# Optimization experiments

Measured on AMD Instinct MI355X. Metric: run time of the kernel, lower is better.

The kernel has to match this reference:

```python
"""Two-layer interleaved hybrid decoder trunk (causal).

Layer i uses token mixer (i mod 2): 0 -> multi-scale retention (chunkwise recurrent form),
1 -> forgetting attention (softmax attention with cumulative log-forget-gate bias).
Every layer: macaron half-step SwiGLU, token mixer, macaron half-step SwiGLU, then a
Gemma-3n style gated per-layer input embedding. Pre-RMSNorm everywhere, one final RMSNorm.

Inputs:
  x            (BATCH, SEQ, D_MODEL)
  p            (DEPTH, BATCH, SEQ, D_PLE)
  norm_w       (DEPTH, 4, D_MODEL)           gains: ffn1, mixer, ffn2, per-layer-input gate
  ffn_w_in     (DEPTH, 2, D_MODEL, 2*D_FF)   [gate | up] for the two half FFNs
  ffn_w_out    (DEPTH, 2, D_FF, D_MODEL)
  ret_w_in     (N_RET, D_MODEL, RET_IN)      [q | k | v | g]
  ret_gn_w     (N_RET, RET_HEADS, RET_DV)
  ret_w_out    (N_RET, RET_HEADS*RET_DV, D_MODEL)
  fox_w_in     (N_FOX, D_MODEL, FOX_IN)      [q | k | v | forget logits]
  fox_b_f      (N_FOX, FOX_HEADS)
  fox_w_out    (N_FOX, D_MODEL, D_MODEL)
  ple_w_proj   (DEPTH, D_PLE, D_MODEL)
  ple_w_gate   (DEPTH, D_MODEL, D_MODEL)
  final_norm_w (D_MODEL,)
Output: (BATCH, SEQ, D_MODEL)
"""
import jax, jax.numpy as jnp
from jax import lax

D_MODEL = 1024
BATCH = 8
SEQ = 4096
DEPTH = 2

N_MIXERS = 2
N_RET = (DEPTH + 1) // 2
N_FOX = DEPTH // 2
D_PLE = 256
D_FF = 2816
EPS = 1e-6
RET_DK = 256
RET_HEADS = D_MODEL // RET_DK
RET_DV = 2 * RET_DK
RET_CHUNK = 128
ROPE_BASE = 10000.0
RET_IN = RET_HEADS * (2 * RET_DK + 2 * RET_DV)
FOX_DH = 64
FOX_HEADS = D_MODEL // FOX_DH
FOX_BLOCK = 128
FOX_IN = 3 * FOX_HEADS * FOX_DH + FOX_HEADS


def rmsnorm(x, w):
    xf = x.astype(jnp.float32)
    y = xf * lax.rsqrt(jnp.mean(xf * xf, axis=-1, keepdims=True) + EPS)
    return (y * w.astype(jnp.float32)).astype(x.dtype)


def swiglu(x, w_in, w_out):
    g, u = jnp.split(x @ w_in, 2, axis=-1)
    return (jax.nn.silu(g) * u) @ w_out


def rotary(x, pos):
    half = x.shape[-1] // 2
    inv_freq = ROPE_BASE ** (-jnp.arange(half, dtype=jnp.float32) / half)
    ang = pos[:, None] * inv_freq[None, :]
    cos = jnp.cos(ang)[None, :, None, :]
    sin = jnp.sin(ang)[None, :, None, :]
    xf = x.astype(jnp.float32)
    x1, x2 = xf[..., :half], xf[..., half:]
    return jnp.concatenate([x1 * cos - x2 * sin, x1 * sin + x2 * cos], axis=-1).astype(x.dtype)


def retention(h, w_in, gn_w, w_out):
    B, S, _ = h.shape
    H, DK, DV, C = RET_HEADS, RET_DK, RET_DV, RET_CHUNK
    NC = S // C
    q, k, v, g = jnp.split(h @ w_in, [H * DK, 2 * H * DK, 2 * H * DK + H * DV], axis=-1)
    pos = jnp.arange(S, dtype=jnp.float32)
    q = rotary(q.reshape(B, S, H, DK), pos)
    k = rotary(k.reshape(B, S, H, DK), pos) * (DK ** -0.5)
    v = v.reshape(B, S, H, DV)
    log_gamma = jnp.log1p(-jnp.exp2(-5.0 - jnp.arange(H, dtype=jnp.float32)))
    idx = jnp.arange(C, dtype=jnp.float32)
    diff = idx[:, None] - idx[None, :]
    decay_intra = jnp.where(diff[None] >= 0,
                            jnp.exp(log_gamma[:, None, None] * jnp.maximum(diff, 0.0)[None]), 0.0)
    zeta = jnp.exp(log_gamma[:, None] * (C - 1 - idx)[None, :])
    xi = jnp.exp(log_gamma[:, None] * (idx + 1)[None, :]).T
    gamma_c = jnp.exp(log_gamma * C)

    def to_chunks(t):
        return t.reshape(B, NC, C, H, t.shape[-1]).transpose(1, 0, 2, 3, 4)

    def step(state, inp):
        qc, kc, vc = inp
        qf, kf, vf = (t.astype(jnp.float32) for t in (qc, kc, vc))
        s = jnp.einsum('bqhd,bkhd->bhqk', qf, kf) * decay_intra[None]
        inner = jnp.einsum('bhqk,bkhe->bqhe', s, vf)
        cross = jnp.einsum('bqhd,bhde->bqhe', qf, state) * xi[None, :, :, None]
        new_state = gamma_c[None, :, None, None] * state + jnp.einsum('bkhd,hk,bkhe->bhde', kf, zeta, vf)
        return new_state, (inner + cross).astype(qc.dtype)

    state0 = jnp.zeros((B, H, DK, DV), jnp.float32)
    _, o = lax.scan(step, state0, (to_chunks(q), to_chunks(k), to_chunks(v)))
    o = o.transpose(1, 0, 2, 3, 4).reshape(B, S, H, DV)
    o = rmsnorm(o, gn_w)
    y = jax.nn.silu(g) * o.reshape(B, S, H * DV)
    return y @ w_out


def forgetting_attention(h, w_in, b_f, w_out):
    B, S, D = h.shape
    H, DH, Q = FOX_HEADS, FOX_DH, FOX_BLOCK
    NB = S // Q
    q, k, v, fz = jnp.split(h @ w_in, [H * DH, 2 * H * DH, 3 * H * DH], axis=-1)
    q = q.reshape(B, S, H, DH).transpose(0, 2, 1, 3)
    k = k.reshape(B, S, H, DH).transpose(0, 2, 1, 3)
    v = v.reshape(B, S, H, DH).transpose(0, 2, 1, 3)
    log_f = jax.nn.log_sigmoid(fz.astype(jnp.float32) + b_f.astype(jnp.float32))
    c = jnp.cumsum(log_f, axis=1).transpose(0, 2, 1)
    kpos = jnp.arange(S)
    scale = DH ** -0.5

    def block(i):
        start = i * Q
        qb = lax.dynamic_slice_in_dim(q, start, Q, axis=2)
        cb = lax.dynamic_slice_in_dim(c, start, Q, axis=2)
        logits = (jnp.einsum('bhqd,bhkd->bhqk', qb, k).astype(jnp.float32) * scale
                  + cb[..., None] - c[:, :, None, :])
        qpos = start + jnp.arange(Q)
        logits = jnp.where((kpos[None, :] <= qpos[:, None])[None, None], logits, -jnp.inf)
        w = jax.nn.softmax(logits, axis=-1)
        return jnp.einsum('bhqk,bhkd->bhqd', w.astype(v.dtype), v)

    o = lax.map(block, jnp.arange(NB))
    o = o.transpose(1, 0, 3, 2, 4).reshape(B, S, H * DH)
    return o @ w_out


def setup_inputs(seed: int = 0) -> dict:
    key = jax.random.key(seed)
    ks = jax.random.split(key, 14)
    f32 = jnp.float32
    nrm = lambda k, shape, fan: jax.random.normal(k, shape, f32) * (fan ** -0.5)
    return {
        "x": jax.random.normal(ks[0], (BATCH, SEQ, D_MODEL), f32),
        "p": jax.random.normal(ks[1], (DEPTH, BATCH, SEQ, D_PLE), f32),
        "norm_w": 1.0 + 0.02 * jax.random.normal(ks[2], (DEPTH, 4, D_MODEL), f32),
        "ffn_w_in": nrm(ks[3], (DEPTH, 2, D_MODEL, 2 * D_FF), D_MODEL),
        "ffn_w_out": nrm(ks[4], (DEPTH, 2, D_FF, D_MODEL), D_FF),
        "ret_w_in": nrm(ks[5], (N_RET, D_MODEL, RET_IN), D_MODEL),
        "ret_gn_w": 1.0 + 0.02 * jax.random.normal(ks[6], (N_RET, RET_HEADS, RET_DV), f32),
        "ret_w_out": nrm(ks[7], (N_RET, RET_HEADS * RET_DV, D_MODEL), RET_HEADS * RET_DV),
        "fox_w_in": nrm(ks[8], (N_FOX, D_MODEL, FOX_IN), D_MODEL),
        "fox_b_f": jax.random.uniform(ks[9], (N_FOX, FOX_HEADS), f32, 1.0, 4.0),
        "fox_w_out": nrm(ks[10], (N_FOX, D_MODEL, D_MODEL), D_MODEL),
        "ple_w_proj": nrm(ks[11], (DEPTH, D_PLE, D_MODEL), D_PLE),
        "ple_w_gate": nrm(ks[12], (DEPTH, D_MODEL, D_MODEL), D_MODEL),
        "final_norm_w": 1.0 + 0.02 * jax.random.normal(ks[13], (D_MODEL,), f32),
    }


def reference(x, p, norm_w, ffn_w_in, ffn_w_out, ret_w_in, ret_gn_w, ret_w_out,
              fox_w_in, fox_b_f, fox_w_out, ple_w_proj, ple_w_gate, final_norm_w):
    h = x
    for i in range(DEPTH):
        nw = norm_w[i]
        h = h + 0.5 * swiglu(rmsnorm(h, nw[0]), ffn_w_in[i, 0], ffn_w_out[i, 0])
        hn = rmsnorm(h, nw[1])
        j = i // N_MIXERS
        if i % N_MIXERS == 0:
            h = h + retention(hn, ret_w_in[j], ret_gn_w[j], ret_w_out[j])
        else:
            h = h + forgetting_attention(hn, fox_w_in[j], fox_b_f[j], fox_w_out[j])
        h = h + 0.5 * swiglu(rmsnorm(h, nw[2]), ffn_w_in[i, 1], ffn_w_out[i, 1])
        gate = jax.nn.sigmoid(rmsnorm(h, nw[3]) @ ple_w_gate[i])
        h = h + gate * (p[i] @ ple_w_proj[i])
    return rmsnorm(h, final_norm_w)
```

## Files before the change

### kernel.hip

```cpp
#include <hip/hip_runtime.h>
#include <hip/hip_cooperative_groups.h>
#include <cstdio>
#include <cstdint>
namespace cg = cooperative_groups;
#define GAS __attribute__((address_space(1)))
#define LAS __attribute__((address_space(3)))
namespace pg8 {
#define PG8_LAS __attribute__((address_space(3)))
typedef unsigned short bf16_t;
typedef short bf16x8 __attribute__((ext_vector_type(8)));
typedef float f32x4 __attribute__((ext_vector_type(4)));
typedef unsigned u32x4 __attribute__((ext_vector_type(4)));
constexpr int BM = 256, BK = 64, HALF = 128, HTB = HALF * BK * 2  , STAGE_BYTES = 8 * HTB, NXCD = 8, WGM = 8;

__host__ __device__ __forceinline__ int lds_byte(int r, int c) { const int st = (r >> 4) * 2 + (c >> 5), rr = r & 15, cc = c & 31, ob = rr * 64 + cc * 2; return st * 1024 + (ob ^ (((ob >> 9) & 1) << 5)); }
__host__ __device__ __forceinline__ void stage_rc(int b, int& R, int& C) { const int st = b / 1024, sb = b % 1024, swz = sb ^ (((sb >> 9) & 1) << 5); R = (st >> 1) * 16 + swz / 64; C = (st & 1) * 32 + (swz % 64) / 2; }
__host__ __device__ __forceinline__ int perm32(int rho) { const int n = rho >> 4, i = rho & 15; return 8 * (i >> 2) + 4 * n + (i & 3); }

struct Unit { int pm, pn; };
struct Gemm { const bf16_t* A; const bf16_t* Bt; int M, N, K; };

struct StaticOrder {
    int nM, nN, nwg, G, c;
    __host__ __device__ void init(int M, int N, int G_, int c_) { nM = M / BM; nN = N / BM; nwg = nM * nN; G = G_; c = c_; }
// ... 2 lines not shown
        int wgid = (int)L; { const int q = nwg / NXCD, r = nwg % NXCD, xcd = wgid % NXCD, off = wgid / NXCD; wgid = (xcd < r ? xcd * (q + 1) : r * (q + 1) + (xcd - r) * q) + off; }
        const int nig = WGM * nN, gid = wgid / nig, fm = gid * WGM, gsz = (nM - fm) < WGM ? (nM - fm) : WGM;
        u.pm = fm + ((wgid % nig) % gsz); u.pn = (wgid % nig) / gsz; return true;
    }
    __device__ __forceinline__ void a_ready(const Unit&) const {}
    __device__ __forceinline__ void done(const Unit&) const {}
};
__device__ __forceinline__ unsigned cvt_pk_bf16(float lo, float hi) { unsigned r; asm volatile("v_cvt_pk_bf16_f32 %0, %1, %2" : "=v"(r) : "v"(lo), "v"(hi)); return r; }
__device__ __forceinline__ u32x4 pack8(const f32x4 v0, const f32x4 v1) { u32x4 w; w.x = cvt_pk_bf16(v0[0], v0[1]); w.y = cvt_pk_bf16(v0[2], v0[3]); w.z = cvt_pk_bf16(v1[0], v1[1]); w.w = cvt_pk_bf16(v1[2], v1[3]); return w; }
__device__ __forceinline__ float bflo(unsigned u) { return __uint_as_float(u << 16); }
__device__ __forceinline__ float bfhi(unsigned u) { return __uint_as_float(u & 0xffff0000u); }
__device__ __forceinline__ void unpack8(const u32x4 w, f32x4& v0, f32x4& v1) { v0 = (f32x4){bflo(w.x), bfhi(w.x), bflo(w.y), bfhi(w.y)}; v1 = (f32x4){bflo(w.z), bfhi(w.z), bflo(w.w), bfhi(w.w)}; }
__device__ __forceinline__ float sigm(float x) { return __builtin_amdgcn_rcpf(1.0f + __builtin_amdgcn_exp2f(-1.4426950408889634f * x)); }
__device__ __forceinline__ f32x4 silu4(const f32x4 x) { return (f32x4){x[0] * sigm(x[0]), x[1] * sigm(x[1]), x[2] * sigm(x[2]), x[3] * sigm(x[3])}; }
__device__ __forceinline__ f32x4 sigm4(const f32x4 x) { return (f32x4){sigm(x[0]), sigm(x[1]), sigm(x[2]), sigm(x[3])}; }
__device__ __forceinline__ float rinv_of(const float* ss, int r) { return 1.0f / sqrtf(ss[r] * (1.0f / 1024.0f) + 1e-6f); }
#define EPI_ARGS const f32x4 (&acc)[2][2][4][2], const Unit& u, int wr, int wc, int fr, int fq
#define EPI_ROWS(ai, m) (u.pm * BM + (ai) * HALF + wr * 64 + (m) * 16 + fr)

struct EpiSwiglu { static constexpr bool PERM = true, AFTER_DRAIN = false; bf16_t* act; const float* ss;
    __device__ __forceinline__ void operator()(EPI_ARGS) const {
        const int col0 = u.pn * HALF + wc * 32 + 8 * fq;
#pragma unroll
        for (int ai = 0; ai < 2; ++ai)
#pragma unroll
            for (int m = 0; m < 4; ++m) { const int r = EPI_ROWS(ai, m); const float ri = rinv_of(ss, r);
                const f32x4 a0 = silu4(acc[ai][0][m][0] * ri) * (acc[ai][1][m][0] * ri), a1 = silu4(acc[ai][0][m][1] * ri) * (acc[ai][1][m][1] * ri);
                *(u32x4*)(act + (size_t)r * 2816 + col0) = pack8(a0, a1); }
    }
};
struct EpiRes { static constexpr bool PERM = true, AFTER_DRAIN = false; const float* hin; float* hout; bf16_t* hb; float* ssn; float scale;
    __device__ __forceinline__ void operator()(EPI_ARGS) const {
#pragma unroll
        for (int ai = 0; ai < 2; ++ai)
#pragma unroll
            for (int m = 0; m < 4; ++m) { const int r = EPI_ROWS(ai, m); float sq = 0.f;
#pragma unroll
                for (int bj = 0; bj < 2; ++bj) { const size_t off = (size_t)r * 1024 + u.pn * BM + bj * HALF + wc * 32 + 8 * fq;
                    const f32x4 v0 = *(const f32x4*)(hin + off) + acc[ai][bj][m][0] * scale, v1 = *(const f32x4*)(hin + off + 4) + acc[ai][bj][m][1] * scale;
                    *(f32x4*)(hout + off) = v0; *(f32x4*)(hout + off + 4) = v1; *(u32x4*)(hb + off) = pack8(v0, v1);
                    sq += (v0[0] * v0[0] + v0[1] * v0[1]) + (v0[2] * v0[2] + v0[3] * v0[3]) + (v1[0] * v1[0] + v1[1] * v1[1]) + (v1[2] * v1[2] + v1[3] * v1[3]); }
                sq += __shfl_xor(sq, 16); sq += __shfl_xor(sq, 32); if (fq == 0) atomicAdd(ssn + r, sq); }
    }
};
struct EpiPle { static constexpr bool PERM = true, AFTER_DRAIN = false; const float* hin; float* hout; bf16_t* hb; float* ssn; const float* ss; const bf16_t* pp;
    __device__ __forceinline__ void operator()(EPI_ARGS) const {
#pragma unroll
        for (int ai = 0; ai < 2; ++ai)
#pragma unroll
            for (int m = 0; m < 4; ++m) { const int r = EPI_ROWS(ai, m); const float ri = rinv_of(ss, r); float sq = 0.f;
#pragma unroll
                for (int bj = 0; bj < 2; ++bj) { const size_t off = (size_t)r * 1024 + u.pn * BM + bj * HALF + wc * 32 + 8 * fq;
                    f32x4 p0, p1; unpack8(*(const u32x4*)(pp + off), p0, p1);
                    const f32x4 v0 = *(const f32x4*)(hin + off) + sigm4(acc[ai][bj][m][0] * ri) * p0, v1 = *(const f32x4*)(hin + off + 4) + sigm4(acc[ai][bj][m][1] * ri) * p1;
                    *(f32x4*)(hout + off) = v0; *(f32x4*)(hout + off + 4) = v1; *(u32x4*)(hb + off) = pack8(v0, v1);
                    sq += (v0[0] * v0[0] + v0[1] * v0[1]) + (v0[2] * v0[2] + v0[3] * v0[3]) + (v1[0] * v1[0] + v1[1] * v1[1]) + (v1[2] * v1[2] + v1[3] * v1[3]); }
                sq += __shfl_xor(sq, 16); sq += __shfl_xor(sq, 32); if (fq == 0) atomicAdd(ssn + r, sq); }
    }
};
struct EpiPlain { static constexpr bool PERM = true, AFTER_DRAIN = false; bf16_t* O; int ldc; const float* ss; int split_cols; size_t split_stride; float scale0;
    __device__ __forceinline__ void operator()(EPI_ARGS) const {
        int colt = u.pn * BM; bf16_t* base = O; float sc = 1.f;
        if (split_cols) { const int t = colt / split_cols; base += (size_t)t * split_stride; colt -= t * split_cols; if (t == 0) sc = scale0; }
        const int col0 = colt + wc * 32 + 8 * fq;
#pragma unroll
        for (int ai = 0; ai < 2; ++ai)
#pragma unroll
            for (int m = 0; m < 4; ++m) { const int r = EPI_ROWS(ai, m); const float ri = (ss ? rinv_of(ss, r) : 1.0f) * sc;
#pragma unroll
                for (int bj = 0; bj < 2; ++bj) *(u32x4*)(base + (size_t)r * ldc + col0 + bj * HALF) = pack8(acc[ai][bj][m][0] * ri, acc[ai][bj][m][1] * ri); }
    }
};
// ... 22 lines not shown
                const f32x4 c01 = cs[0], c23 = cs[1], c45 = cs[2], c67 = cs[3];
                const f32x4 x10 = acc[ai][0][m][0] * f, x11 = acc[ai][0][m][1] * f, x20 = acc[ai][1][m][0] * f, x21 = acc[ai][1][m][1] * f;
                const f32x4 cc0 = (f32x4){c01[0], c01[2], c23[0], c23[2]}, sn0 = (f32x4){c01[1], c01[3], c23[1], c23[3]};
                const f32x4 cc1 = (f32x4){c45[0], c45[2], c67[0], c67[2]}, sn1 = (f32x4){c45[1], c45[3], c67[1], c67[3]};
                const f32x4 y10 = x10 * cc0 - x20 * sn0, y11 = x11 * cc1 - x21 * sn1, y20 = x10 * sn0 + x20 * cc0, y21 = x11 * sn1 + x21 * cc1;
                bf16_t* rowp = outp + (size_t)r * 1024 + hd * 256 + j0;
                *(u32x4*)(rowp) = pack8(y10, y11); *(u32x4*)(rowp + HALF) = pack8(y20, y21); }
    }
};
struct EpiRetGate { static constexpr bool PERM = true, AFTER_DRAIN = false; bf16_t* Y; const float* ss; const float* hss; const float* gnw;
    __device__ __forceinline__ void operator()(EPI_ARGS) const {
        const int hd = u.pn >> 1;
#pragma unroll
        for (int ai = 0; ai < 2; ++ai)
#pragma unroll
            for (int m = 0; m < 4; ++m) { const int r = EPI_ROWS(ai, m); const float ri = rinv_of(ss, r); const float hr = 1.0f / sqrtf(hss[(size_t)r * 4 + hd] * (1.0f / 512.0f) + 1e-6f);
#pragma unroll
                for (int bj = 0; bj < 2; ++bj) { const int c = u.pn * BM + bj * HALF + wc * 32 + 8 * fq; bf16_t* p = Y + (size_t)r * 2048 + c;
                    f32x4 o0, o1; unpack8(*(const u32x4*)p, o0, o1);
                    const f32x4 g0 = *(const f32x4*)(gnw + c) * hr, g1 = *(const f32x4*)(gnw + c + 4) * hr;
                    *(u32x4*)p = pack8(silu4(acc[ai][bj][m][0] * ri) * o0 * g0, silu4(acc[ai][bj][m][1] * ri) * o1 * g1); }
            }
    }
};
template <class Epi, class Sched, bool ALIGN_EPI = false, bool SP2 = false>
__device__ __forceinline__ void gemm_phase(PG8_LAS unsigned char* lds, const Gemm g, const Sched& S, const Epi& E) {
    int tid_ = threadIdx.x; asm volatile("" : "+v"(tid_));
    const int tid = tid_, wid = __builtin_amdgcn_readfirstlane(tid >> 6), lane = tid & 63, wr = wid >> 2, wc = wid & 3, fr = lane & 15, fq = lane >> 4;
    const int K = g.K, nt = K / BK;
    unsigned voffA[2], voffB[2];
#pragma unroll
// ... 417 lines not shown
    }
    __syncthreads();
}
constexpr int BATCH = 8, SEQ = 4096, DM = 1024, T = BATCH * SEQ, DFF = 2816, DPLE = 256;
constexpr int NWAVES = 8;
typedef unsigned short bf16;
typedef unsigned v4u __attribute__((ext_vector_type(4)));
typedef unsigned v2u __attribute__((ext_vector_type(2)));
typedef float f32x4 __attribute__((ext_vector_type(4)));
typedef short bf16x8 __attribute__((ext_vector_type(8)));
typedef short v4i16 __attribute__((ext_vector_type(4)));
__device__ __forceinline__ unsigned f2bf(float f) { unsigned u = __builtin_bit_cast(unsigned, f); return (u + 0x7fffu + ((u >> 16) & 1u)) >> 16; }
__device__ __forceinline__ unsigned pk2(float lo, float hi) { return f2bf(lo) | (f2bf(hi) << 16); }

constexpr size_t MiB = 1u << 20;
constexpr size_t WS_SS = 0;
constexpr size_t WS_HSS = 1280 * 1024;
constexpr size_t WS_BAR = 1856 * 1024;
constexpr size_t WS_LOGF = 2 * MiB;
constexpr size_t WS_ROPE = 4 * MiB;
constexpr size_t WS_WFFI = 8 * MiB;
constexpr size_t WS_WFFO = 52 * MiB;
constexpr size_t WS_WRIN = 74 * MiB;
constexpr size_t WS_WRG = 82 * MiB;
constexpr size_t WS_WRO = 86 * MiB;
constexpr size_t WS_WFIN = 90 * MiB;
constexpr size_t WS_WFZ = 96 * MiB;
constexpr size_t WS_WFO = 97 * MiB;
constexpr size_t WS_WPG = 99 * MiB;
constexpr size_t WS_WPP = 103 * MiB;
constexpr size_t WS_HB = 104 * MiB;
constexpr size_t WS_PB = 168 * MiB;
constexpr size_t WS_POOL = 200 * MiB;
constexpr size_t WS_END = 456 * MiB;
constexpr int LDS_BYTES = 147456, RING_BYTES = 131072;

namespace ret {
constexpr int KP = 544, VP = 144, PPI = 144;
constexpr int L_K = 0, L_V = L_K + 64 * KP, L_P = L_V + 64 * VP, L_ST = L_P + 64 * PPI, L_END = L_ST + 64 * KP;
static_assert(L_END <= RING_BYTES, "retention LDS");
#define MFMA16(a, b, c) __builtin_amdgcn_mfma_f32_16x16x32_bf16((a), (b), (c), 0, 0, 0)
__device__ __forceinline__ bf16x8 trfrag(const LAS char* p, int pitch) {
    const v4i16 lo = __builtin_amdgcn_ds_read_tr16_b64_v4i16((LAS v4i16*)p), hi = __builtin_amdgcn_ds_read_tr16_b64_v4i16((LAS v4i16*)(p + 4 * pitch));
    return (bf16x8){lo[0], lo[1], lo[2], lo[3], hi[0], hi[1], hi[2], hi[3]};
}
__device__ __forceinline__ void ret_phase(LAS char* L, const bf16* Qt, const bf16* Kt, bf16* VO, float* hss, int vcu, bool live = true) {
    int tid_ = threadIdx.x; asm volatile("" : "+v"(tid_));
    const int tid = tid_, lane = tid & 63, w = __builtin_amdgcn_readfirstlane(tid >> 6), m16 = lane & 15, g = lane >> 4, q4 = m16 >> 2, p4 = lane & 3;
    const int ib = w >> 1, half = w & 1;
// ... 38 lines not shown
            for (int s = 0; s < 8; ++s) { const bf16x8 a = *(const LAS bf16x8*)(L + L_ST + (16 * eb + m16) * KP + (32 * s + 8 * g) * 2); oa[ee] = MFMA16(a, qf[s], oa[ee]); } }
        __syncthreads();
        bf16x8 vt[2][4];
#pragma unroll
        for (int ks = 0; ks < 2; ++ks)
#pragma unroll
            for (int eb = 0; eb < 4; ++eb) vt[ks][eb] = trfrag(L + L_V + (32 * ks) * VP + (16 * eb) * 2 + troff_v, VP);
#pragma unroll
        for (int ks = 0; ks < 2; ++ks) { const bf16x8 pf = *(const LAS bf16x8*)(L + L_P + (16 * ib + m16) * PPI + (32 * ks + 8 * g) * 2);
            if (half == 0) { oa[0] = MFMA16(vt[ks][0], pf, oa[0]); oa[1] = MFMA16(vt[ks][1], pf, oa[1]); }
            else           { oa[0] = MFMA16(vt[ks][2], pf, oa[0]); oa[1] = MFMA16(vt[ks][3], pf, oa[1]); } }
        { const size_t tok = tok0 + (size_t)c * 64 + 16 * ib + m16; float sq = 0.f;
#pragma unroll
            for (int ee = 0; ee < 2; ++ee) { const f32x4 o = oa[ee]; sq += (o[0] * o[0] + o[1] * o[1]) + (o[2] * o[2] + o[3] * o[3]);
                if (live) *(v2u*)(VO + tok * 2048 + h * 512 + es * 64 + 16 * (2 * half + ee) + 4 * g) = (v2u){pk2(o[0], o[1]), pk2(o[2], o[3])}; }
            sq += __shfl_xor(sq, 16); sq += __shfl_xor(sq, 32); if (g == 0 && live) atomicAdd(hss + tok * 4 + h, sq); }
#pragma unroll
        for (int ks = 0; ks < 2; ++ks)
#pragma unroll
            for (int dd = 0; dd < 2; ++dd) { const bf16x8 kt = trfrag(L + L_K + (32 * ks) * KP + (16 * (2 * w + dd)) * 2 + troff_k, KP);
#pragma unroll
                for (int eb = 0; eb < 4; ++eb) st[dd][eb] = MFMA16(kt, vt[ks][eb], st[dd][eb]); }
#pragma unroll
        for (int dd = 0; dd < 2; ++dd)
#pragma unroll
            for (int eb = 0; eb < 4; ++eb) { st[dd][eb] = st[dd][eb] * gC; const f32x4 s = st[dd][eb];
                *(LAS v2u*)(L + L_ST + (16 * eb + m16) * KP + (16 * (2 * w + dd) + 4 * g) * 2) = (v2u){pk2(s[0], s[1]), pk2(s[2], s[3])}; }
        __syncthreads();
    }
#undef RET_LOAD
}
// ... 32 lines not shown
typedef const volatile __attribute__((address_space(4))) unsigned long long* kargp_t;
#define KARG(i) ((unsigned long long)(*((kargp_t)__builtin_amdgcn_kernarg_segment_ptr() + (i))))
#define KIN(i) ((const float*)KARG(i))
#define KOUT ((float*)KARG(14))
#define KWS ((unsigned char*)KARG(15))
#define SEAM() do { XcdBarrier b_; b_.bar = (unsigned*)(KWS + WS_BAR); b_.x = xb_xcc_id(); b_.st = (volatile LAS unsigned*)(F.lds + RING_BYTES) + 8; xcd_barrier(b_); } while (0)
#define GEMM_PHASE(EpiT, Aop, Bop, N_, K_, Eobj) do { pg8::Gemm g_{(const pg8::bf16_t*)(Aop), (const pg8::bf16_t*)(Bop), T, (N_), (K_)}; pg8::StaticOrder S_; S_.init(T, (N_), F.G, (int)blockIdx.x); \
        pg8::gemm_phase<EpiT, pg8::StaticOrder, true, true>(F.lds, g_, S_, (Eobj)); } while (0)

__device__ __forceinline__ void p0_prologue(const Frame& F) {
    unsigned char* ws = KWS;
    const float* norm_w = KIN(2);
    float* SS = (float*)(ws + WS_SS); float* HSS = (float*)(ws + WS_HSS);
    const int gw = F.vcu * NWAVES + F.wave, NGW = F.G * NWAVES, gtid = gw * 64 + F.lane, NGT = NGW * 64;
    LAS float* scr = (LAS float*)(F.lds + F.wave * 16384);
    for (int i = gtid; i < 8 * T + 4 * T; i += NGT) { if (i < 8 * T) SS[T + i] = 0.f; else HSS[i - 8 * T] = 0.f; }
    { float* ROPE = (float*)(ws + WS_ROPE);
      for (int i = gtid; i < 4096 * 128; i += NGT) { const int pos = i >> 7, j = i & 127;
        const float inv = exp2f(-(float)j * (13.287712379549449f / 128.0f)); const float ang = (float)pos * inv;
        double tr = (double)ang * 0.15915494309189535; tr -= rint(tr); const float tf = (float)tr;
        ROPE[2 * i] = __builtin_amdgcn_cosf(tf); ROPE[2 * i + 1] = __builtin_amdgcn_sinf(tf); } }
    { const float* x = KIN(0); bf16* HB = (bf16*)(ws + WS_HB);
      for (int m = gw; m < T / 2; m += NGW) {
        f32x4 v[2][4];
#pragma unroll
        for (int rr = 0; rr < 2; ++rr)
#pragma unroll
            for (int j = 0; j < 4; ++j) v[rr][j] = __builtin_nontemporal_load((const f32x4*)(x + (size_t)(m + rr * (T / 2)) * DM) + F.lane + 64 * j);
#pragma unroll
        for (int rr = 0; rr < 2; ++rr) { float s = 0.f; unsigned long long* o8 = (unsigned long long*)(HB + (size_t)(m + rr * (T / 2)) * DM) + F.lane;
#pragma unroll
            for (int j = 0; j < 4; ++j) { const f32x4 q = v[rr][j]; s += (q.x * q.x + q.y * q.y) + (q.z * q.z + q.w * q.w); o8[64 * j] = (unsigned long long)pk2(q.x, q.y) | ((unsigned long long)pk2(q.z, q.w) << 32); }
            s = wave_sum(s); if (F.lane == 0) SS[m + rr * (T / 2)] = s; } } }
    { const float* pin = KIN(1); bf16* PB = (bf16*)(ws + WS_PB);
      for (int i = gtid; i < 2 * T * DPLE / 16; i += NGT) { f32x4 v[4];
#pragma unroll
        for (int j = 0; j < 4; ++j) v[j] = __builtin_nontemporal_load((const f32x4*)pin + (size_t)j * (2 * T * DPLE / 16) + i);
#pragma unroll
        for (int j = 0; j < 4; ++j) ((unsigned long long*)PB)[(size_t)j * (2 * T * DPLE / 16) + i] = (unsigned long long)pk2(v[j].x, v[j].y) | ((unsigned long long)pk2(v[j].z, v[j].w) << 32); } }
    { const float* fox_w_in = KIN(8); bf16* WFZ = (bf16*)(ws + WS_WFZ);
      for (int i = gtid; i < 16 * 1024; i += NGT) { const int n = i >> 10, k = i & 1023; WFZ[i] = (bf16)f2bf(fox_w_in[(size_t)k * 3088 + 3072 + n] * norm_w[(4 + 1) * DM + k]); } }
#pragma unroll 1
    for (int fi = 0; fi < 4; ++fi) { const int li = fi >> 1, f = fi & 1;
        PREP(KIN(3) + (size_t)fi * DM * 2 * DFF, DM, 2 * DFF, (bf16*)(ws + WS_WFFI) + (size_t)fi * 2 * DFF * DM, 2 * DFF, 1, 0, norm_w + (li * 4 + (f ? 2 : 0)) * DM);
        PREP(KIN(4) + (size_t)fi * DFF * DM, DFF, DM, (bf16*)(ws + WS_WFFO) + (size_t)fi * DM * DFF, DM, 0, 0, (const float*)nullptr); }
    PREP(KIN(5), DM, 6144, (bf16*)(ws + WS_WRIN), 4096, 0, 0, norm_w + 1 * DM);
    PREP(KIN(5), DM, 6144, (bf16*)(ws + WS_WRG), 2048, 0, 4096, norm_w + 1 * DM);
    PREP(KIN(7), 2048, DM, (bf16*)(ws + WS_WRO), DM, 0, 0, (const float*)nullptr);
    PREP(KIN(8), DM, 3088, (bf16*)(ws + WS_WFIN), 3072, 0, 0, norm_w + (4 + 1) * DM);
    PREP(KIN(10), DM, DM, (bf16*)(ws + WS_WFO), DM, 0, 0, (const float*)nullptr);
#pragma unroll 1
    for (int li = 0; li < 2; ++li) {
        PREP(KIN(12) + (size_t)li * DM * DM, DM, DM, (bf16*)(ws + WS_WPG) + (size_t)li * DM * DM, DM, 0, 0, norm_w + (li * 4 + 3) * DM);
        PREP(KIN(11) + (size_t)li * DPLE * DM, DPLE, DM, (bf16*)(ws + WS_WPP) + (size_t)li * DM * DPLE, DM, 0, 0, (const float*)nullptr); }
}

template <int FI, int SITE, bool FIRST, bool WITH_PP> __device__ __forceinline__ void ffn_half(const Frame& F, cg::grid_group& grid) {
#ifdef PROBE_FFI
    { unsigned char* ws = KWS; pg8::EpiSwiglu E{(pg8::bf16_t*)(ws + WS_POOL), (const float*)(ws + WS_SS) + (size_t)SITE * T};
      GEMM_PHASE(pg8::EpiSwiglu, ws + WS_HB, (bf16*)(ws + WS_WFFI) + (size_t)FI * 2 * DFF * DM, 2 * DFF, DM, E); }
    SEAM();
#endif
    { unsigned char* ws = KWS; pg8::EpiSwiglu E{(pg8::bf16_t*)(ws + WS_POOL), (const float*)(ws + WS_SS) + (size_t)SITE * T};
      GEMM_PHASE(pg8::EpiSwiglu, ws + WS_HB, (bf16*)(ws + WS_WFFI) + (size_t)FI * 2 * DFF * DM, 2 * DFF, DM, E); }
    SEAM();
    { unsigned char* ws = KWS; float* hres = KOUT; pg8::EpiRes E{FIRST ? KIN(0) : (const float*)hres, hres, (pg8::bf16_t*)(ws + WS_HB), (float*)(ws + WS_SS) + (size_t)(SITE + 1) * T, 0.5f};
      GEMM_PHASE(pg8::EpiRes, ws + WS_POOL, (bf16*)(ws + WS_WFFO) + (size_t)FI * DM * DFF, DM, DFF, E); }
    if (WITH_PP) { unsigned char* ws = KWS; constexpr int LI = FI >> 1; pg8::EpiPlain E{(pg8::bf16_t*)(ws + WS_POOL + 176 * MiB), DM, (const float*)nullptr, 0, 0, 1.0f};
      GEMM_PHASE(pg8::EpiPlain, (bf16*)(ws + WS_PB) + (size_t)LI * T * DPLE, (bf16*)(ws + WS_WPP) + (size_t)LI * DM * DPLE, DM, DPLE, E); }
    SEAM();
}
template <int LI> __device__ __forceinline__ void ple_phase(const Frame& F, cg::grid_group& grid) {
    { unsigned char* ws = KWS; float* hres = KOUT; float* SS = (float*)(ws + WS_SS);
      pg8::EpiPle E{hres, hres, (pg8::bf16_t*)(ws + WS_HB), SS + (size_t)(4 * LI + 4) * T, SS + (size_t)(4 * LI + 3) * T, (const pg8::bf16_t*)(ws + WS_POOL + 176 * MiB)};
      GEMM_PHASE(pg8::EpiPle, ws + WS_HB, (bf16*)(ws + WS_WPG) + (size_t)LI * DM * DM, DM, DM, E); }
    SEAM();
}
__device__ __forceinline__ void retention_mixer(const Frame& F, cg::grid_group& grid) {
    { unsigned char* ws = KWS; pg8::EpiRetIn E{(pg8::bf16_t*)(ws + WS_POOL), (pg8::bf16_t*)(ws + WS_POOL + 64 * MiB), (pg8::bf16_t*)(ws + WS_POOL + 128 * MiB), (const float*)(ws + WS_SS) + T, (const float*)(ws + WS_ROPE)};
      GEMM_PHASE(pg8::EpiRetIn, ws + WS_HB, ws + WS_WRIN, 4096, DM, E); }
    SEAM();
#ifdef PROBE_RET
    { unsigned char* ws = KWS; ret::ret_phase((LAS char*)F.lds, (const bf16*)(ws + WS_POOL), (const bf16*)(ws + WS_POOL + 64 * MiB), (bf16*)(ws + WS_POOL + 128 * MiB), (float*)(ws + WS_HSS), F.vcu, KARG(15) == 1ull); }
    SEAM();
#endif
    { unsigned char* ws = KWS; ret::ret_phase((LAS char*)F.lds, (const bf16*)(ws + WS_POOL), (const bf16*)(ws + WS_POOL + 64 * MiB), (bf16*)(ws + WS_POOL + 128 * MiB), (float*)(ws + WS_HSS), F.vcu); }
    SEAM();
    { unsigned char* ws = KWS; pg8::EpiRetGate E{(pg8::bf16_t*)(ws + WS_POOL + 128 * MiB), (const float*)(ws + WS_SS) + T, (const float*)(ws + WS_HSS), KIN(6)};
      GEMM_PHASE(pg8::EpiRetGate, ws + WS_HB, ws + WS_WRG, 2048, DM, E); }
    SEAM();
    { unsigned char* ws = KWS; float* hres = KOUT; pg8::EpiRes E{hres, hres, (pg8::bf16_t*)(ws + WS_HB), (float*)(ws + WS_SS) + 2 * (size_t)T, 1.0f};
      GEMM_PHASE(pg8::EpiRes, ws + WS_POOL + 128 * MiB, ws + WS_WRO, DM, 2048, E); }
    SEAM();
}
__device__ __forceinline__ void fox_mixer(const Frame& F, cg::grid_group& grid, unsigned char* lds_generic) {
    { unsigned char* ws = KWS; pg8::EpiPlain E{(pg8::bf16_t*)(ws + WS_POOL), DM, (const float*)(ws + WS_SS) + 5 * (size_t)T, DM, (size_t)(64 * MiB / 2), attn_body::C2};
      GEMM_PHASE(pg8::EpiPlain, ws + WS_HB, ws + WS_WFIN, 3072, DM, E); }
    { unsigned char* ws = KWS; const bf16* HB = (const bf16*)(ws + WS_HB); const bf16* WFZ = (const bf16*)(ws + WS_WFZ); float* LOGF = (float*)(ws + WS_LOGF); const float* ssm = (const float*)(ws + WS_SS) + 5 * (size_t)T; const float* fox_b_f = KIN(9);
      const int gw = F.vcu * NWAVES + F.wave, NGW = F.G * NWAVES;
      for (int task = gw; task < T / 16; task += NGW) {
        const int m16 = F.lane & 15, g = F.lane >> 4; f32x4 a4 = (f32x4){0.f, 0.f, 0.f, 0.f};
        const bf16* ar = HB + (size_t)(16 * task + m16) * DM + 8 * g; const bf16* br = WFZ + (size_t)m16 * DM + 8 * g;
#pragma unroll 8
        for (int s = 0; s < 32; ++s) a4 = __builtin_amdgcn_mfma_f32_16x16x32_bf16(*(const bf16x8*)(ar + 32 * s), *(const bf16x8*)(br + 32 * s), a4, 0, 0, 0);
        const float bfh = fox_b_f[m16];
#pragma unroll
        for (int r = 0; r < 4; ++r) { const int t = 16 * task + 4 * g + r; const float z = a4[r] * pg8::rinv_of(ssm, t) + bfh;
            LOGF[(size_t)t * 16 + m16] = fminf(z, 0.f) - log1pf(__expf(-fabsf(z))); } } }
    SEAM();
    {
        unsigned char* ws = KWS; const float* LOGF = (const float*)(ws + WS_LOGF);
        const int bh = F.vcu >> 1, b = bh >> 4, h = bh & 15; LAS float* nb = (LAS float*)(F.lds + attn_body::LDS_NB); LAS float* wtot = (LAS float*)(F.lds + attn_body::LDS_WS);
        float v[8]; float run = 0.f;
// ... 3 lines not shown
#pragma unroll
        for (int o = 1; o < 64; o <<= 1) { const float y = __shfl_up(incl, o); if (F.lane >= o) incl += y; }
        if (F.lane == 63) wtot[F.wave] = incl;
        __syncthreads();
        float off = incl - run;
        for (int w2 = 0; w2 < F.wave; ++w2) off += wtot[w2];
#pragma unroll
        for (int q = 0; q < 8; ++q) nb[8 * F.tid + q] = -(off + v[q]) * 1.4426950408889634f;
        __syncthreads();
        const attn_body::bf16* FQ = (const attn_body::bf16*)(ws + WS_POOL);
        const attn_body::AttnTensors AT{FQ, FQ + (size_t)T * DM, FQ + (size_t)2 * T * DM, (attn_body::bf16*)FQ};
        const attn_body::StaticOrder S((int)F.G, (int)blockIdx.x);
        attn_body::attn_phase<attn_body::StaticOrder>((char*)lds_generic, AT, S);
    }
    SEAM();
    { unsigned char* ws = KWS; float* hres = KOUT; pg8::EpiRes E{hres, hres, (pg8::bf16_t*)(ws + WS_HB), (float*)(ws + WS_SS) + 6 * (size_t)T, 1.0f};
      GEMM_PHASE(pg8::EpiRes, ws + WS_POOL, ws + WS_WFO, DM, DM, E); }
    SEAM();
}

__global__ void __launch_bounds__(NWAVES * 64, 2) hybrid_fwd(Args args) {
    extern __shared__ __attribute__((aligned(16))) unsigned char lds[];
    cg::grid_group grid = cg::this_grid();
    Frame F; F.lds = (LAS unsigned char*)lds; F.tid = threadIdx.x; F.lane = F.tid & 63; F.wave = __builtin_amdgcn_readfirstlane(F.tid >> 6);
    F.G = gridDim.x; { const int bx = blockIdx.x; F.vcu = (F.G % 8 == 0) ? (bx % 8) * (F.G / 8) + bx / 8 : bx; }
    if (F.tid < 64) ((LAS unsigned*)(F.lds + RING_BYTES))[F.tid] = 0u;
    __syncthreads();
    (void)xcd_barrier_post((unsigned*)(KWS + WS_BAR), (volatile LAS unsigned*)(F.lds + RING_BYTES) + 8);
    p0_prologue(F);
    grid.sync();
#ifdef PROBE_P0
    p0_prologue(F);
    SEAM();
#endif
    ffn_half<0, 0, true, false>(F, grid);
    retention_mixer(F, grid);
    ffn_half<1, 2, false, true>(F, grid);
    ple_phase<0>(F, grid);
    ffn_half<2, 4, false, false>(F, grid);
    fox_mixer(F, grid, lds);
    ffn_half<3, 6, false, true>(F, grid);
    ple_phase<1>(F, grid);
#ifdef PROBE_SYNC
#pragma unroll 1
    for (int i_ = 0; i_ < PROBE_SYNC; ++i_) grid.sync();
#endif
    { float* hres = KOUT; const float* final_norm_w = KIN(13); const int gw = F.vcu * NWAVES + F.wave, NGW = F.G * NWAVES;
      for (int m = gw; m < T; m += NGW) {
        f32x4* xr = (f32x4*)(hres + (size_t)m * DM) + F.lane; const f32x4* wr = (const f32x4*)final_norm_w + F.lane; f32x4 v[4]; float s = 0.f;
#pragma unroll
        for (int j = 0; j < 4; ++j) { v[j] = xr[64 * j]; s += (v[j].x * v[j].x + v[j].y * v[j].y) + (v[j].z * v[j].z + v[j].w * v[j].w); }
        const float ri = 1.0f / sqrtf(wave_sum(s) * (1.0f / DM) + 1e-6f);
#pragma unroll
        for (int j = 0; j < 4; ++j) xr[64 * j] = v[j] * ri * wr[64 * j];
      } }
}

extern "C" void kernel_launch(void* const* d_in, const int* in_sizes, int n_in, void* d_out, int out_size, void* d_ws, size_t ws_size, hipStream_t stream) {
    static int grid = 0;
    if (grid == 0) {
        if (n_in != 14 || out_size != T * DM || ws_size < WS_END) { fprintf(stderr, "kernel_launch: unexpected shapes (n_in %d out %d ws %zu)\n", n_in, out_size, ws_size); grid = -1; return; }
        int dev = 0, cus = 0, per_cu = 0;
        if (hipGetDevice(&dev) != hipSuccess || hipDeviceGetAttribute(&cus, hipDeviceAttributeMultiprocessorCount, dev) != hipSuccess) { grid = -1; return; }
        if (hipFuncSetAttribute((const void*)hybrid_fwd, hipFuncAttributeMaxDynamicSharedMemorySize, LDS_BYTES) != hipSuccess) { fprintf(stderr, "kernel_launch: hipFuncSetAttribute failed\n"); grid = -1; return; }
        if (hipOccupancyMaxActiveBlocksPerMultiprocessor(&per_cu, (const void*)hybrid_fwd, NWAVES * 64, LDS_BYTES) != hipSuccess || per_cu < 1) { fprintf(stderr, "kernel_launch: occupancy query says %d\n", per_cu); per_cu = 1; }
        (void)hipGetLastError();
// ... 12 lines not shown
```

Measured before the change: 4.487 ms.

## Keep residual stream in bf16 and replace row-norm atomics with partial-sum slots

The residual stream now lives only in bf16 (in the HB workspace for layer 0 and reusing the output buffer for layer 1), instead of an fp32 copy plus a bf16 shadow. This cuts residual read and write traffic in every epilogue. Per-row sum-of-squares for RMSNorm are written into 16 per-row partial slots and summed by readers, which removes the atomicAdds and the zeroing pass. The risk is lower accuracy, since the residual accumulates in bf16 across layers. The final layer writes fp32 into the pool for the last norm.

New measurement: 4.394 ms. 1.02x faster.

```diff
diff --git a/kernel.hip b/kernel.hip
--- a/kernel.hip
+++ b/kernel.hip
@@ -40,7 +40,9 @@
 __device__ __forceinline__ float sigm(float x) { return __builtin_amdgcn_rcpf(1.0f + __builtin_amdgcn_exp2f(-1.4426950408889634f * x)); }
 __device__ __forceinline__ f32x4 silu4(const f32x4 x) { return (f32x4){x[0] * sigm(x[0]), x[1] * sigm(x[1]), x[2] * sigm(x[2]), x[3] * sigm(x[3])}; }
 __device__ __forceinline__ f32x4 sigm4(const f32x4 x) { return (f32x4){sigm(x[0]), sigm(x[1]), sigm(x[2]), sigm(x[3])}; }
-__device__ __forceinline__ float rinv_of(const float* ss, int r) { return 1.0f / sqrtf(ss[r] * (1.0f / 1024.0f) + 1e-6f); }
+__device__ __forceinline__ float sum16(const float* p) { const f32x4* q = (const f32x4*)p; const f32x4 a = q[0], b = q[1], c = q[2], d = q[3];
+    return (((a[0] + a[1]) + (a[2] + a[3])) + ((b[0] + b[1]) + (b[2] + b[3]))) + (((c[0] + c[1]) + (c[2] + c[3])) + ((d[0] + d[1]) + (d[2] + d[3]))); }
+__device__ __forceinline__ float rinv_of(const float* ss, int r) { return 1.0f / sqrtf(sum16(ss + (size_t)r * 16) * (1.0f / 1024.0f) + 1e-6f); }
 #define EPI_ARGS const f32x4 (&acc)[2][2][4][2], const Unit& u, int wr, int wc, int fr, int fq
 #define EPI_ROWS(ai, m) (u.pm * BM + (ai) * HALF + wr * 64 + (m) * 16 + fr)
 
@@ -55,7 +57,7 @@
                 *(u32x4*)(act + (size_t)r * 2816 + col0) = pack8(a0, a1); }
     }
 };
-struct EpiRes { static constexpr bool PERM = true, AFTER_DRAIN = false; const float* hin; float* hout; bf16_t* hb; float* ssn; float scale;
+struct EpiRes { static constexpr bool PERM = true, AFTER_DRAIN = false; const bf16_t* rin; bf16_t* rout; float* ssn; float scale;
     __device__ __forceinline__ void operator()(EPI_ARGS) const {
 #pragma unroll
         for (int ai = 0; ai < 2; ++ai)
@@ -63,13 +65,14 @@
             for (int m = 0; m < 4; ++m) { const int r = EPI_ROWS(ai, m); float sq = 0.f;
 #pragma unroll
                 for (int bj = 0; bj < 2; ++bj) { const size_t off = (size_t)r * 1024 + u.pn * BM + bj * HALF + wc * 32 + 8 * fq;
-                    const f32x4 v0 = *(const f32x4*)(hin + off) + acc[ai][bj][m][0] * scale, v1 = *(const f32x4*)(hin + off + 4) + acc[ai][bj][m][1] * scale;
-                    *(f32x4*)(hout + off) = v0; *(f32x4*)(hout + off + 4) = v1; *(u32x4*)(hb + off) = pack8(v0, v1);
+                    f32x4 h0, h1; unpack8(*(const u32x4*)(rin + off), h0, h1);
+                    const f32x4 v0 = h0 + acc[ai][bj][m][0] * scale, v1 = h1 + acc[ai][bj][m][1] * scale;
+                    *(u32x4*)(rout + off) = pack8(v0, v1);
                     sq += (v0[0] * v0[0] + v0[1] * v0[1]) + (v0[2] * v0[2] + v0[3] * v0[3]) + (v1[0] * v1[0] + v1[1] * v1[1]) + (v1[2] * v1[2] + v1[3] * v1[3]); }
-                sq += __shfl_xor(sq, 16); sq += __shfl_xor(sq, 32); if (fq == 0) atomicAdd(ssn + r, sq); }
+                sq += __shfl_xor(sq, 16); sq += __shfl_xor(sq, 32); if (fq == 0) ssn[(size_t)r * 16 + u.pn * 4 + wc] = sq; }
     }
 };
-struct EpiPle { static constexpr bool PERM = true, AFTER_DRAIN = false; const float* hin; float* hout; bf16_t* hb; float* ssn; const float* ss; const bf16_t* pp;
+template <bool F32OUT> struct EpiPle { static constexpr bool PERM = true, AFTER_DRAIN = false; const bf16_t* rin; bf16_t* rout; float* fout; float* ssn; const float* ss; const bf16_t* pp;
     __device__ __forceinline__ void operator()(EPI_ARGS) const {
 #pragma unroll
         for (int ai = 0; ai < 2; ++ai)
@@ -77,11 +80,12 @@
             for (int m = 0; m < 4; ++m) { const int r = EPI_ROWS(ai, m); const float ri = rinv_of(ss, r); float sq = 0.f;
 #pragma unroll
                 for (int bj = 0; bj < 2; ++bj) { const size_t off = (size_t)r * 1024 + u.pn * BM + bj * HALF + wc * 32 + 8 * fq;
-                    f32x4 p0, p1; unpack8(*(const u32x4*)(pp + off), p0, p1);
-                    const f32x4 v0 = *(const f32x4*)(hin + off) + sigm4(acc[ai][bj][m][0] * ri) * p0, v1 = *(const f32x4*)(hin + off + 4) + sigm4(acc[ai][bj][m][1] * ri) * p1;
-                    *(f32x4*)(hout + off) = v0; *(f32x4*)(hout + off + 4) = v1; *(u32x4*)(hb + off) = pack8(v0, v1);
-                    sq += (v0[0] * v0[0] + v0[1] * v0[1]) + (v0[2] * v0[2] + v0[3] * v0[3]) + (v1[0] * v1[0] + v1[1] * v1[1]) + (v1[2] * v1[2] + v1[3] * v1[3]); }
-                sq += __shfl_xor(sq, 16); sq += __shfl_xor(sq, 32); if (fq == 0) atomicAdd(ssn + r, sq); }
+                    f32x4 p0, p1, h0, h1; unpack8(*(const u32x4*)(pp + off), p0, p1); unpack8(*(const u32x4*)(rin + off), h0, h1);
+                    const f32x4 v0 = h0 + sigm4(acc[ai][bj][m][0] * ri) * p0, v1 = h1 + sigm4(acc[ai][bj][m][1] * ri) * p1;
+                    if (F32OUT) { *(f32x4*)(fout + off) = v0; *(f32x4*)(fout + off + 4) = v1; }
+                    else { *(u32x4*)(rout + off) = pack8(v0, v1);
+                        sq += (v0[0] * v0[0] + v0[1] * v0[1]) + (v0[2] * v0[2] + v0[3] * v0[3]) + (v1[0] * v1[0] + v1[1] * v1[1]) + (v1[2] * v1[2] + v1[3] * v1[3]); } }
+                if (!F32OUT) { sq += __shfl_xor(sq, 16); sq += __shfl_xor(sq, 32); if (fq == 0) ssn[(size_t)r * 16 + u.pn * 4 + wc] = sq; } }
     }
 };
 struct EpiPlain { static constexpr bool PERM = true, AFTER_DRAIN = false; bf16_t* O; int ldc; const float* ss; int split_cols; size_t split_stride; float scale0;
@@ -134,7 +138,7 @@
 #pragma unroll
         for (int ai = 0; ai < 2; ++ai)
 #pragma unroll
-            for (int m = 0; m < 4; ++m) { const int r = EPI_ROWS(ai, m); const float ri = rinv_of(ss, r); const float hr = 1.0f / sqrtf(hss[(size_t)r * 4 + hd] * (1.0f / 512.0f) + 1e-6f);
+            for (int m = 0; m < 4; ++m) { const int r = EPI_ROWS(ai, m); const float ri = rinv_of(ss, r); const float hr = 1.0f / sqrtf(sum16(hss + ((size_t)r * 4 + hd) * 16) * (1.0f / 512.0f) + 1e-6f);
 #pragma unroll
                 for (int bj = 0; bj < 2; ++bj) { const int c = u.pn * BM + bj * HALF + wc * 32 + 8 * fq; bf16_t* p = Y + (size_t)r * 2048 + c;
                     f32x4 o0, o1; unpack8(*(const u32x4*)p, o0, o1);
@@ -582,8 +586,8 @@
 __device__ __forceinline__ unsigned pk2(float lo, float hi) { return f2bf(lo) | (f2bf(hi) << 16); }
 
 constexpr size_t MiB = 1u << 20;
-constexpr size_t WS_SS = 0;
-constexpr size_t WS_HSS = 1280 * 1024;
+constexpr size_t WS_SS = 456 * MiB;
+constexpr size_t WS_HSS = 474 * MiB;
 constexpr size_t WS_BAR = 1856 * 1024;
 constexpr size_t WS_LOGF = 2 * MiB;
 constexpr size_t WS_ROPE = 4 * MiB;
@@ -600,7 +604,7 @@
 constexpr size_t WS_HB = 104 * MiB;
 constexpr size_t WS_PB = 168 * MiB;
 constexpr size_t WS_POOL = 200 * MiB;
-constexpr size_t WS_END = 456 * MiB;
+constexpr size_t WS_END = 482 * MiB;
 constexpr int LDS_BYTES = 147456, RING_BYTES = 131072;
 
 namespace ret {
@@ -669,7 +673,7 @@
 #pragma unroll
             for (int ee = 0; ee < 2; ++ee) { const f32x4 o = oa[ee]; sq += (o[0] * o[0] + o[1] * o[1]) + (o[2] * o[2] + o[3] * o[3]);
                 if (live) *(v2u*)(VO + tok * 2048 + h * 512 + es * 64 + 16 * (2 * half + ee) + 4 * g) = (v2u){pk2(o[0], o[1]), pk2(o[2], o[3])}; }
-            sq += __shfl_xor(sq, 16); sq += __shfl_xor(sq, 32); if (g == 0 && live) atomicAdd(hss + tok * 4 + h, sq); }
+            sq += __shfl_xor(sq, 16); sq += __shfl_xor(sq, 32); if (g == 0 && live) hss[(tok * 4 + h) * 16 + es * 2 + half] = sq; }
 #pragma unroll
         for (int ks = 0; ks < 2; ++ks)
 #pragma unroll
@@ -732,7 +736,6 @@
     float* SS = (float*)(ws + WS_SS); float* HSS = (float*)(ws + WS_HSS);
     const int gw = F.vcu * NWAVES + F.wave, NGW = F.G * NWAVES, gtid = gw * 64 + F.lane, NGT = NGW * 64;
     LAS float* scr = (LAS float*)(F.lds + F.wave * 16384);
-    for (int i = gtid; i < 8 * T + 4 * T; i += NGT) { if (i < 8 * T) SS[T + i] = 0.f; else HSS[i - 8 * T] = 0.f; }
     { float* ROPE = (float*)(ws + WS_ROPE);
       for (int i = gtid; i < 4096 * 128; i += NGT) { const int pos = i >> 7, j = i & 127;
         const float inv = exp2f(-(float)j * (13.287712379549449f / 128.0f)); const float ang = (float)pos * inv;
@@ -749,7 +752,7 @@
         for (int rr = 0; rr < 2; ++rr) { float s = 0.f; unsigned long long* o8 = (unsigned long long*)(HB + (size_t)(m + rr * (T / 2)) * DM) + F.lane;
 #pragma unroll
             for (int j = 0; j < 4; ++j) { const f32x4 q = v[rr][j]; s += (q.x * q.x + q.y * q.y) + (q.z * q.z + q.w * q.w); o8[64 * j] = (unsigned long long)pk2(q.x, q.y) | ((unsigned long long)pk2(q.z, q.w) << 32); }
-            s = wave_sum(s); if (F.lane == 0) SS[m + rr * (T / 2)] = s; } } }
+            s = wave_sum(s); if (F.lane < 16) SS[(size_t)(m + rr * (T / 2)) * 16 + F.lane] = F.lane == 0 ? s : 0.f; } } }
     { const float* pin = KIN(1); bf16* PB = (bf16*)(ws + WS_PB);
       for (int i = gtid; i < 2 * T * DPLE / 16; i += NGT) { f32x4 v[4];
 #pragma unroll
@@ -773,29 +776,30 @@
         PREP(KIN(11) + (size_t)li * DPLE * DM, DPLE, DM, (bf16*)(ws + WS_WPP) + (size_t)li * DM * DPLE, DM, 0, 0, (const float*)nullptr); }
 }
 
-template <int FI, int SITE, bool FIRST, bool WITH_PP> __device__ __forceinline__ void ffn_half(const Frame& F, cg::grid_group& grid) {
+template <int LI> __device__ __forceinline__ bf16* resid() { return LI ? (bf16*)KOUT : (bf16*)(KWS + WS_HB); }
+template <int FI, int SITE, bool WITH_PP> __device__ __forceinline__ void ffn_half(const Frame& F, cg::grid_group& grid) {
 #ifdef PROBE_FFI
-    { unsigned char* ws = KWS; pg8::EpiSwiglu E{(pg8::bf16_t*)(ws + WS_POOL), (const float*)(ws + WS_SS) + (size_t)SITE * T};
-      GEMM_PHASE(pg8::EpiSwiglu, ws + WS_HB, (bf16*)(ws + WS_WFFI) + (size_t)FI * 2 * DFF * DM, 2 * DFF, DM, E); }
+    { unsigned char* ws = KWS; pg8::EpiSwiglu E{(pg8::bf16_t*)(ws + WS_POOL), (const float*)(ws + WS_SS) + (size_t)SITE * T * 16};
+      GEMM_PHASE(pg8::EpiSwiglu, resid<(FI >> 1)>(), (bf16*)(ws + WS_WFFI) + (size_t)FI * 2 * DFF * DM, 2 * DFF, DM, E); }
     SEAM();
 #endif
-    { unsigned char* ws = KWS; pg8::EpiSwiglu E{(pg8::bf16_t*)(ws + WS_POOL), (const float*)(ws + WS_SS) + (size_t)SITE * T};
-      GEMM_PHASE(pg8::EpiSwiglu, ws + WS_HB, (bf16*)(ws + WS_WFFI) + (size_t)FI * 2 * DFF * DM, 2 * DFF, DM, E); }
-    SEAM();
-    { unsigned char* ws = KWS; float* hres = KOUT; pg8::EpiRes E{FIRST ? KIN(0) : (const float*)hres, hres, (pg8::bf16_t*)(ws + WS_HB), (float*)(ws + WS_SS) + (size_t)(SITE + 1) * T, 0.5f};
+    { unsigned char* ws = KWS; pg8::EpiSwiglu E{(pg8::bf16_t*)(ws + WS_POOL), (const float*)(ws + WS_SS) + (size_t)SITE * T * 16};
+      GEMM_PHASE(pg8::EpiSwiglu, resid<(FI >> 1)>(), (bf16*)(ws + WS_WFFI) + (size_t)FI * 2 * DFF * DM, 2 * DFF, DM, E); }
+    SEAM();
+    { unsigned char* ws = KWS; bf16* R = resid<(FI >> 1)>(); pg8::EpiRes E{(const pg8::bf16_t*)R, (pg8::bf16_t*)R, (float*)(ws + WS_SS) + (size_t)(SITE + 1) * T * 16, 0.5f};
       GEMM_PHASE(pg8::EpiRes, ws + WS_POOL, (bf16*)(ws + WS_WFFO) + (size_t)FI * DM * DFF, DM, DFF, E); }
     if (WITH_PP) { unsigned char* ws = KWS; constexpr int LI = FI >> 1; pg8::EpiPlain E{(pg8::bf16_t*)(ws + WS_POOL + 176 * MiB), DM, (const float*)nullptr, 0, 0, 1.0f};
       GEMM_PHASE(pg8::EpiPlain, (bf16*)(ws + WS_PB) + (size_t)LI * T * DPLE, (bf16*)(ws + WS_WPP) + (size_t)LI * DM * DPLE, DM, DPLE, E); }
     SEAM();
 }
 template <int LI> __device__ __forceinline__ void ple_phase(const Frame& F, cg::grid_group& grid) {
-    { unsigned char* ws = KWS; float* hres = KOUT; float* SS = (float*)(ws + WS_SS);
-      pg8::EpiPle E{hres, hres, (pg8::bf16_t*)(ws + WS_HB), SS + (size_t)(4 * LI + 4) * T, SS + (size_t)(4 * LI + 3) * T, (const pg8::bf16_t*)(ws + WS_POOL + 176 * MiB)};
-      GEMM_PHASE(pg8::EpiPle, ws + WS_HB, (bf16*)(ws + WS_WPG) + (size_t)LI * DM * DM, DM, DM, E); }
+    { unsigned char* ws = KWS; float* SS = (float*)(ws + WS_SS); bf16* R = resid<LI>();
+      pg8::EpiPle<LI == 1> E{(const pg8::bf16_t*)R, (pg8::bf16_t*)KOUT, (float*)(ws + WS_POOL), SS + (size_t)(4 * LI + 4) * T * 16, SS + (size_t)(4 * LI + 3) * T * 16, (const pg8::bf16_t*)(ws + WS_POOL + 176 * MiB)};
+      GEMM_PHASE(pg8::EpiPle<LI == 1>, R, (bf16*)(ws + WS_WPG) + (size_t)LI * DM * DM, DM, DM, E); }
     SEAM();
 }
 __device__ __forceinline__ void retention_mixer(const Frame& F, cg::grid_group& grid) {
-    { unsigned char* ws = KWS; pg8::EpiRetIn E{(pg8::bf16_t*)(ws + WS_POOL), (pg8::bf16_t*)(ws + WS_POOL + 64 * MiB), (pg8::bf16_t*)(ws + WS_POOL + 128 * MiB), (const float*)(ws + WS_SS) + T, (const float*)(ws + WS_ROPE)};
+    { unsigned char* ws = KWS; pg8::EpiRetIn E{(pg8::bf16_t*)(ws + WS_POOL), (pg8::bf16_t*)(ws + WS_POOL + 64 * MiB), (pg8::bf16_t*)(ws + WS_POOL + 128 * MiB), (const float*)(ws + WS_SS) + (size_t)T * 16, (const float*)(ws + WS_ROPE)};
       GEMM_PHASE(pg8::EpiRetIn, ws + WS_HB, ws + WS_WRIN, 4096, DM, E); }
     SEAM();
 #ifdef PROBE_RET
@@ -804,17 +808,17 @@
 #endif
     { unsigned char* ws = KWS; ret::ret_phase((LAS char*)F.lds, (const bf16*)(ws + WS_POOL), (const bf16*)(ws + WS_POOL + 64 * MiB), (bf16*)(ws + WS_POOL + 128 * MiB), (float*)(ws + WS_HSS), F.vcu); }
     SEAM();
-    { unsigned char* ws = KWS; pg8::EpiRetGate E{(pg8::bf16_t*)(ws + WS_POOL + 128 * MiB), (const float*)(ws + WS_SS) + T, (const float*)(ws + WS_HSS), KIN(6)};
+    { unsigned char* ws = KWS; pg8::EpiRetGate E{(pg8::bf16_t*)(ws + WS_POOL + 128 * MiB), (const float*)(ws + WS_SS) + (size_t)T * 16, (const float*)(ws + WS_HSS), KIN(6)};
       GEMM_PHASE(pg8::EpiRetGate, ws + WS_HB, ws + WS_WRG, 2048, DM, E); }
     SEAM();
-    { unsigned char* ws = KWS; float* hres = KOUT; pg8::EpiRes E{hres, hres, (pg8::bf16_t*)(ws + WS_HB), (float*)(ws + WS_SS) + 2 * (size_t)T, 1.0f};
+    { unsigned char* ws = KWS; pg8::EpiRes E{(const pg8::bf16_t*)(ws + WS_HB), (pg8::bf16_t*)(ws + WS_HB), (float*)(ws + WS_SS) + 2 * (size_t)T * 16, 1.0f};
       GEMM_PHASE(pg8::EpiRes, ws + WS_POOL + 128 * MiB, ws + WS_WRO, DM, 2048, E); }
     SEAM();
 }
 __device__ __forceinline__ void fox_mixer(const Frame& F, cg::grid_group& grid, unsigned char* lds_generic) {
-    { unsigned char* ws = KWS; pg8::EpiPlain E{(pg8::bf16_t*)(ws + WS_POOL), DM, (const float*)(ws + WS_SS) + 5 * (size_t)T, DM, (size_t)(64 * MiB / 2), attn_body::C2};
-      GEMM_PHASE(pg8::EpiPlain, ws + WS_HB, ws + WS_WFIN, 3072, DM, E); }
-    { unsigned char* ws = KWS; const bf16* HB = (const bf16*)(ws + WS_HB); const bf16* WFZ = (const bf16*)(ws + WS_WFZ); float* LOGF = (float*)(ws + WS_LOGF); const float* ssm = (const float*)(ws + WS_SS) + 5 * (size_t)T; const float* fox_b_f = KIN(9);
+    { unsigned char* ws = KWS; pg8::EpiPlain E{(pg8::bf16_t*)(ws + WS_POOL), DM, (const float*)(ws + WS_SS) + 5 * (size_t)T * 16, DM, (size_t)(64 * MiB / 2), attn_body::C2};
+      GEMM_PHASE(pg8::EpiPlain, KOUT, ws + WS_WFIN, 3072, DM, E); }
+    { unsigned char* ws = KWS; const bf16* HB = (const bf16*)KOUT; const bf16* WFZ = (const bf16*)(ws + WS_WFZ); float* LOGF = (float*)(ws + WS_LOGF); const float* ssm = (const float*)(ws + WS_SS) + 5 * (size_t)T * 16; const float* fox_b_f = KIN(9);
       const int gw = F.vcu * NWAVES + F.wave, NGW = F.G * NWAVES;
       for (int task = gw; task < T / 16; task += NGW) {
         const int m16 = F.lane & 15, g = F.lane >> 4; f32x4 a4 = (f32x4){0.f, 0.f, 0.f, 0.f};
@@ -848,7 +852,7 @@
         attn_body::attn_phase<attn_body::StaticOrder>((char*)lds_generic, AT, S);
     }
     SEAM();
-    { unsigned char* ws = KWS; float* hres = KOUT; pg8::EpiRes E{hres, hres, (pg8::bf16_t*)(ws + WS_HB), (float*)(ws + WS_SS) + 6 * (size_t)T, 1.0f};
+    { unsigned char* ws = KWS; bf16* R = (bf16*)KOUT; pg8::EpiRes E{(const pg8::bf16_t*)R, (pg8::bf16_t*)R, (float*)(ws + WS_SS) + 6 * (size_t)T * 16, 1.0f};
       GEMM_PHASE(pg8::EpiRes, ws + WS_POOL, ws + WS_WFO, DM, DM, E); }
     SEAM();
 }
@@ -867,23 +871,23 @@
     p0_prologue(F);
     SEAM();
 #endif
-    ffn_half<0, 0, true, false>(F, grid);
+    ffn_half<0, 0, false>(F, grid);
     retention_mixer(F, grid);
-    ffn_half<1, 2, false, true>(F, grid);
+    ffn_half<1, 2, true>(F, grid);
     ple_phase<0>(F, grid);
-    ffn_half<2, 4, false, false>(F, grid);
+    ffn_half<2, 4, false>(F, grid);
     fox_mixer(F, grid, lds);
-    ffn_half<3, 6, false, true>(F, grid);
+    ffn_half<3, 6, true>(F, grid);
     ple_phase<1>(F, grid);
 #ifdef PROBE_SYNC
 #pragma unroll 1
     for (int i_ = 0; i_ < PROBE_SYNC; ++i_) grid.sync();
 #endif
-    { float* hres = KOUT; const float* final_norm_w = KIN(13); const int gw = F.vcu * NWAVES + F.wave, NGW = F.G * NWAVES;
+    { float* hres = KOUT; const float* hfin = (const float*)(KWS + WS_POOL); const float* final_norm_w = KIN(13); const int gw = F.vcu * NWAVES + F.wave, NGW = F.G * NWAVES;
       for (int m = gw; m < T; m += NGW) {
-        f32x4* xr = (f32x4*)(hres + (size_t)m * DM) + F.lane; const f32x4* wr = (const f32x4*)final_norm_w + F.lane; f32x4 v[4]; float s = 0.f;
-#pragma unroll
-        for (int j = 0; j < 4; ++j) { v[j] = xr[64 * j]; s += (v[j].x * v[j].x + v[j].y * v[j].y) + (v[j].z * v[j].z + v[j].w * v[j].w); }
+        const f32x4* xi = (const f32x4*)(hfin + (size_t)m * DM) + F.lane; f32x4* xr = (f32x4*)(hres + (size_t)m * DM) + F.lane; const f32x4* wr = (const f32x4*)final_norm_w + F.lane; f32x4 v[4]; float s = 0.f;
+#pragma unroll
+        for (int j = 0; j < 4; ++j) { v[j] = xi[64 * j]; s += (v[j].x * v[j].x + v[j].y * v[j].y) + (v[j].z * v[j].z + v[j].w * v[j].w); }
         const float ri = 1.0f / sqrtf(wave_sum(s) * (1.0f / DM) + 1e-6f);
 #pragma unroll
         for (int j = 0; j < 4; ++j) xr[64 * j] = v[j] * ri * wr[64 * j];
```
